# Kernel tuning notes

Measured on AMD Instinct MI355X. Metric: run time of the kernel, lower is better.

Reference implementation:

```python
"""Two layers of a hybrid diffusion / flow-matching backbone over latent tokens with a context prefix.

Inputs:
  x      (BATCH, SEQ, D_MODEL)      noisy latent tokens on a grid (row = t // GRID_W, col = t % GRID_W)
  c      (BATCH, D_MODEL)           per-sample conditioning vector (timestep + pooled condition)
  ctx    (BATCH, CTX_LEN, D_MODEL)  un-noised context tokens (prefix of the same trunk)
  c_ctx  (D_MODEL,)                 learned constant modulation vector for context tokens
  per-layer weights stacked on a leading DEPTH axis.
Output: latent stream (BATCH, SEQ, D_MODEL).

Each layer: sandwich RMSNorm + adaLN modulation around ONE parallel mixer sub-layer whose single
combined input projection feeds four token mixers (short gated conv, multi-head latent attention,
2-D neighbourhood attention, Fourier mixing), each widened with a SiLU gate path, projected to
D_MODEL, merged by per-channel sigmoid gates and passed through one output projection.
"""
import jax, jax.numpy as jnp
from jax import lax
import numpy as np

D_MODEL = 2048
BATCH = 4
SEQ = 2048
DEPTH = 2

GRID_W = 64
CTX_LEN = 256
CONV_W = 1024
CONV_K = 3
MLA_HEADS = 8
MLA_NOPE = 128
MLA_ROPE = 64
MLA_V = 128
Q_LORA = 512
KV_LORA = 256
MLA_W = MLA_HEADS * MLA_V
MLA_SCALE = (MLA_NOPE + MLA_ROPE) ** -0.5
NA_HEADS = 16
NA_HD = 64
NA_W = NA_HEADS * NA_HD
NA_KH = 8
NA_KW = 16
NA_SCALE = NA_HD ** -0.5
FNET_GROUPS = 4
FNET_GW = 256
FNET_W = FNET_GROUPS * FNET_GW

N_BRANCH = 4
Q_BLOCK = 128
ROPE_THETA = 10000.0
EPS = 1e-6
IN_WIDTHS = (KV_LORA + MLA_ROPE, NA_W, NA_W, Q_LORA, NA_W, CONV_W, CONV_W, CONV_W, FNET_W,
             CONV_W, MLA_W, NA_W, FNET_W, N_BRANCH * D_MODEL)
KV_COLS = KV_LORA + MLA_ROPE + 2 * NA_W
N_IN = sum(IN_WIDTHS)


def _split(h, widths):
    offs = np.cumsum(widths)[:-1].tolist()
    return jnp.split(h, offs, axis=-1)


def _rmsnorm(x, g):
    xf = x.astype(jnp.float32)
    y = xf * lax.rsqrt(jnp.mean(xf * xf, axis=-1, keepdims=True) + EPS)
    return (y * g.astype(jnp.float32)).astype(x.dtype)


def _heads(t, h, d):
    return t.reshape(t.shape[0], t.shape[1], h, d)


def _axial_rope(x):
    n = x.shape[1]
    nf = MLA_ROPE // 4
    t = jnp.arange(n, dtype=jnp.int32)
    pos = jnp.stack([t // GRID_W, t % GRID_W], axis=-1).astype(jnp.float32)
    inv = ROPE_THETA ** (-jnp.arange(nf, dtype=jnp.float32) / nf)
    ang = pos[:, :, None] * inv
    cos = jnp.cos(ang)[None, :, None]
    sin = jnp.sin(ang)[None, :, None]
    xr = x.astype(jnp.float32).reshape(x.shape[:-1] + (2, 2, nf))
    a, b = xr[..., 0, :], xr[..., 1, :]
    out = jnp.stack([a * cos - b * sin, a * sin + b * cos], axis=-2)
    return out.reshape(x.shape).astype(x.dtype)


def _dense_attention(q, k, v, scale):
    b, s, h, d = q.shape
    nb = s // Q_BLOCK
    qb = q.reshape(b, nb, Q_BLOCK, h, d).swapaxes(0, 1)

    def one(qi):
        sc = jnp.einsum('bqhd,bkhd->bhqk', qi, k, preferred_element_type=jnp.float32) * scale
        p = jax.nn.softmax(sc, axis=-1).astype(v.dtype)
        return jnp.einsum('bhqk,bkhv->bqhv', p, v)

    out = lax.map(one, qb)
    return out.swapaxes(0, 1).reshape(b, s, h, v.shape[-1])


def _neighbourhood_attention(q, k, v, kc, vc, rpb):
    b, s, h, d = q.shape
    rows = s // GRID_W
    kh = min(NA_KH, rows)
    kw = NA_KW
    qg = q.reshape(b, rows, GRID_W, h, d).swapaxes(0, 1)
    kg = k.reshape(b, rows, GRID_W, h, d)
    vg = v.reshape(b, rows, GRID_W, h, d)
    row_start = jnp.clip(jnp.arange(rows, dtype=jnp.int32) - kh // 2, 0, rows - kh)
    cols = jnp.arange(GRID_W, dtype=jnp.int32)
    col_idx = jnp.clip(cols - kw // 2, 0, GRID_W - kw)[:, None] + jnp.arange(kw, dtype=jnp.int32)
    col_off = col_idx - cols[:, None] + (NA_KW - 1)

    def one(args):
        r, qr = args
        rs = row_start[r]
        kn = lax.dynamic_slice_in_dim(kg, rs, kh, axis=1)[:, :, col_idx]
        vn = lax.dynamic_slice_in_dim(vg, rs, kh, axis=1)[:, :, col_idx]
        row_off = rs + jnp.arange(kh, dtype=jnp.int32) - r + (NA_KH - 1)
        bias = rpb[:, row_off[None, :, None], col_off[:, None, :]].astype(jnp.float32)
        s_nb = jnp.einsum('bchd,bicjhd->bhcij', qr, kn, preferred_element_type=jnp.float32) * NA_SCALE + bias
        s_cx = jnp.einsum('bchd,bkhd->bhck', qr, kc, preferred_element_type=jnp.float32) * NA_SCALE
        logits = jnp.concatenate([s_nb.reshape(b, h, GRID_W, kh * kw), s_cx], axis=-1)
        p = jax.nn.softmax(logits, axis=-1).astype(v.dtype)
        p_nb = p[..., :kh * kw].reshape(b, h, GRID_W, kh, kw)
        p_cx = p[..., kh * kw:]
        return (jnp.einsum('bhcij,bicjhd->bchd', p_nb, vn)
                + jnp.einsum('bhck,bkhd->bchd', p_cx, vc))

    out = lax.map(one, (jnp.arange(rows, dtype=jnp.int32), qg))
    return out.swapaxes(0, 1).reshape(b, s, h * d)


def _short_conv(z, w):
    return lax.conv_general_dilated(z, w.astype(z.dtype)[:, None, :], (1,),
                                    [(CONV_K // 2, CONV_K // 2)],
                                    dimension_numbers=('NWC', 'WIO', 'NWC'),
                                    feature_group_count=z.shape[-1])


def _fourier(v):
    b, n, _ = v.shape
    f = jnp.fft.fft2(v.astype(jnp.float32).reshape(b, n, FNET_GROUPS, FNET_GW), axes=(1, 3), norm='ortho')
    return f.real.reshape(b, n, FNET_W).astype(v.dtype)


def _mla_kv(h, g_kv, w_ukv, rotate):
    b, n, _ = h.shape
    c_kv, k_r = _split(h, (KV_LORA, MLA_ROPE))
    kv = (_rmsnorm(c_kv, g_kv) @ w_ukv).reshape(b, n, MLA_HEADS, MLA_NOPE + MLA_V)
    k_nope, v = _split(kv, (MLA_NOPE, MLA_V))
    k_r = k_r[:, :, None, :]
    if rotate:
        k_r = _axial_rope(k_r)
    k = jnp.concatenate([k_nope, jnp.broadcast_to(k_r, (b, n, MLA_HEADS, MLA_ROPE))], axis=-1)
    return k, v


def _mla_q(h, g_q, w_uq, rotate):
    b, n, _ = h.shape
    q = (_rmsnorm(h, g_q) @ w_uq).reshape(b, n, MLA_HEADS, MLA_NOPE + MLA_ROPE)
    q_nope, q_r = _split(q, (MLA_NOPE, MLA_ROPE))
    if rotate:
        q_r = _axial_rope(q_r)
    return jnp.concatenate([q_nope, q_r], axis=-1)


def _combine(parts, mla_o, na_o, conv_w, w_p_conv, w_p_mla, w_p_na, w_p_fnet, w_out):
    cb, cc, cx, fv, g_cv, g_ml, g_na, g_fn, mg = parts[5:]
    conv_o = cb * _short_conv(cc * cx, conv_w)
    fn_o = _fourier(fv)
    b, n, _ = mg.shape
    gates = jax.nn.sigmoid(mg).reshape(b, n, N_BRANCH, D_MODEL)
    branches = ((conv_o, g_cv, w_p_conv), (mla_o, g_ml, w_p_mla), (na_o, g_na, w_p_na), (fn_o, g_fn, w_p_fnet))
    m = gates[:, :, 0] * ((conv_o * jax.nn.silu(g_cv)) @ w_p_conv)
    for i in range(1, N_BRANCH):
        o, g, w = branches[i]
        m = m + gates[:, :, i] * ((o * jax.nn.silu(g)) @ w)
    return m @ w_out


def _layer(xc, xl, c, c_ctx, g_pre, g_post, w_ada, b_ada, w_in, g_q, g_kv, w_uq, w_ukv,
           conv_w, na_rpb, w_p_conv, w_p_mla, w_p_na, w_p_fnet, w_out, ctx_out):
    shl, scl, gtl = jnp.split(jax.nn.silu(c) @ w_ada + b_ada, 3, axis=-1)
    shc, scc, gtc = jnp.split(jax.nn.silu(c_ctx) @ w_ada + b_ada, 3, axis=-1)
    ul = _rmsnorm(xl, g_pre) * (1 + scl[:, None]) + shl[:, None]
    uc = _rmsnorm(xc, g_pre) * (1 + scc) + shc
    b, s, _ = xl.shape

    pl = _split(ul @ w_in, IN_WIDTHS)
    if ctx_out:
        pc = _split(uc @ w_in, IN_WIDTHS)
    else:
        pc = _split(uc @ w_in[:, :KV_COLS], IN_WIDTHS[:3])

    kc_m, vc_m = _mla_kv(pc[0], g_kv, w_ukv, False)
    kc_n = _heads(pc[1], NA_HEADS, NA_HD)
    vc_n = _heads(pc[2], NA_HEADS, NA_HD)

    kl_m, vl_m = _mla_kv(pl[0], g_kv, w_ukv, True)
    ql_m = _mla_q(pl[3], g_q, w_uq, True)
    mla_l = _dense_attention(ql_m, jnp.concatenate([kc_m, kl_m], axis=1),
                             jnp.concatenate([vc_m, vl_m], axis=1), MLA_SCALE).reshape(b, s, MLA_W)
    na_l = _neighbourhood_attention(_heads(pl[4], NA_HEADS, NA_HD), _heads(pl[1], NA_HEADS, NA_HD),
                                    _heads(pl[2], NA_HEADS, NA_HD), kc_n, vc_n, na_rpb)
    yl = _combine(pl, mla_l, na_l, conv_w, w_p_conv, w_p_mla, w_p_na, w_p_fnet, w_out)
    xl_new = xl + gtl[:, None] * _rmsnorm(yl, g_post)

    if not ctx_out:
        return None, xl_new
    qc_m = _mla_q(pc[3], g_q, w_uq, False)
    mla_c = _dense_attention(qc_m, kc_m, vc_m, MLA_SCALE).reshape(xc.shape[0], xc.shape[1], MLA_W)
    na_c = _dense_attention(_heads(pc[4], NA_HEADS, NA_HD), kc_n, vc_n, NA_SCALE).reshape(xc.shape[0], xc.shape[1], NA_W)
    yc = _combine(pc, mla_c, na_c, conv_w, w_p_conv, w_p_mla, w_p_na, w_p_fnet, w_out)
    xc_new = xc + gtc * _rmsnorm(yc, g_post)
    return xc_new, xl_new


def setup_inputs(seed: int = 0) -> dict:
    key = jax.random.key(seed)
    ks = jax.random.split(key, 20)

    def nrm(k, shape, scale):
        return jax.random.normal(k, shape, jnp.float32) * scale

    return {
        'x': nrm(ks[0], (BATCH, SEQ, D_MODEL), 1.0),
        'c': nrm(ks[1], (BATCH, D_MODEL), 1.0),
        'ctx': nrm(ks[2], (BATCH, CTX_LEN, D_MODEL), 1.0),
        'c_ctx': nrm(ks[3], (D_MODEL,), 1.0),
        'g_pre': 1.0 + nrm(ks[4], (DEPTH, D_MODEL), 0.05),
        'g_post': 1.0 + nrm(ks[5], (DEPTH, D_MODEL), 0.05),
        'w_ada': nrm(ks[6], (DEPTH, D_MODEL, 3 * D_MODEL), 0.5 * D_MODEL ** -0.5),
        'b_ada': nrm(ks[7], (DEPTH, 3 * D_MODEL), 0.02),
        'w_in': nrm(ks[8], (DEPTH, D_MODEL, N_IN), D_MODEL ** -0.5),
        'g_q': 1.0 + nrm(ks[9], (DEPTH, Q_LORA), 0.05),
        'g_kv': 1.0 + nrm(ks[10], (DEPTH, KV_LORA), 0.05),
        'w_uq': nrm(ks[11], (DEPTH, Q_LORA, MLA_HEADS * (MLA_NOPE + MLA_ROPE)), Q_LORA ** -0.5),
        'w_ukv': nrm(ks[12], (DEPTH, KV_LORA, MLA_HEADS * (MLA_NOPE + MLA_V)), KV_LORA ** -0.5),
        'conv_w': nrm(ks[13], (DEPTH, CONV_K, CONV_W), CONV_K ** -0.5),
        'na_rpb': nrm(ks[14], (DEPTH, NA_HEADS, 2 * NA_KH - 1, 2 * NA_KW - 1), 0.1),
        'w_p_conv': nrm(ks[15], (DEPTH, CONV_W, D_MODEL), CONV_W ** -0.5),
        'w_p_mla': nrm(ks[16], (DEPTH, MLA_W, D_MODEL), MLA_W ** -0.5),
        'w_p_na': nrm(ks[17], (DEPTH, NA_W, D_MODEL), NA_W ** -0.5),
        'w_p_fnet': nrm(ks[18], (DEPTH, FNET_W, D_MODEL), FNET_W ** -0.5),
        'w_out': nrm(ks[19], (DEPTH, D_MODEL, D_MODEL), D_MODEL ** -0.5),
    }


def reference(x, c, ctx, c_ctx, g_pre, g_post, w_ada, b_ada, w_in, g_q, g_kv, w_uq, w_ukv,
              conv_w, na_rpb, w_p_conv, w_p_mla, w_p_na, w_p_fnet, w_out):
    xl, xc = x, ctx
    for i in range(DEPTH):
        xc, xl = _layer(xc, xl, c, c_ctx, g_pre[i], g_post[i], w_ada[i], b_ada[i], w_in[i],
                        g_q[i], g_kv[i], w_uq[i], w_ukv[i], conv_w[i], na_rpb[i],
                        w_p_conv[i], w_p_mla[i], w_p_na[i], w_p_fnet[i], w_out[i],
                        i < DEPTH - 1)
    return xl
```

## Files before the change

### kernel.hip

```cpp
#include <hip/hip_runtime.h>
#include <hip/hip_cooperative_groups.h>
#include <cstdio>
#include <cstdint>
namespace cg = cooperative_groups;
#ifndef PROBE_DUP
#define PROBE_DUP -1
#endif

#define GAS __attribute__((address_space(1)))
typedef unsigned short bf16_t;
typedef GAS bf16_t gbf;
typedef GAS float gf32;
typedef GAS unsigned char gu8;
typedef float f32x4 __attribute__((ext_vector_type(4)));
typedef unsigned u32x4 __attribute__((ext_vector_type(4)));
typedef unsigned u32x2 __attribute__((ext_vector_type(2)));

constexpr int DM = 2048, NB = 4, SEQ = 2048, CTXL = 256, DEPTH = 2;
constexpr int NLAT = NB * SEQ, NCTX = NB * CTXL, NROW = NLAT + NCTX;
constexpr int N_IN = 20288, NP = 20480;
constexpr int PP = 12288 + 64;
constexpr int KP2 = DM + 64;
constexpr int KP1 = 1024 + 64;
constexpr int KP4 = 4096 + 64;
// ... 367 lines not shown
    static constexpr bool PERM = true, CHAIN = false;
    gbf* P; int row0; gbf* NK; gbf* NV; gbf* NQ; gbf* MG;
    __device__ __forceinline__ EpiInProj z(int) const { return *this; }
    __device__ __forceinline__ void operator()(int row, int col, f32x4 a, f32x4 b) const {
        if (col >= C_MG) {
#pragma unroll
            for (int i = 0; i < 4; ++i) { a[i] = sigmoidf_(fminf(fmaxf(a[i], -30.f), 30.f)); b[i] = sigmoidf_(fminf(fmaxf(b[i], -30.f), 30.f)); }
        } else if (col >= C_GCV) {
#pragma unroll
            for (int i = 0; i < 4; ++i) { a[i] = siluf_(a[i]); b[i] = siluf_(b[i]); }
        } else if (col >= C_NAQ && col < C_CB) { a = a * NASCALE; b = b * NASCALE; }
        const int r = row0 + row;
        if (col >= C_MG) { const int cc = col - C_MG; __builtin_nontemporal_store(pk8(a, b), (GAS u32x4*)(MG + mg_off(cc >> 11, r, cc & 2047))); }
        else if (col >= C_NAK && col < C_CB && !(col >= C_QL && col < C_NAQ)) {
            const int sel = (col < C_NAV) ? 0 : (col < C_QL) ? 1 : 2, cc = (col < C_NAV) ? col - C_NAK : (col < C_QL) ? col - C_NAV : col - C_NAQ;
            __builtin_nontemporal_store(pk8(a, b), (GAS u32x4*)(NK + (size_t)sel * ((WS_NV - WS_NK) / 2) + hm_row(r, cc >> 6, 16) * 64 + (cc & 63)));
        } else __builtin_nontemporal_store(pk8(a, b), (GAS u32x4*)(P + (size_t)r * PP + col));
    }
};
struct EpiInProjC1 {
    static constexpr bool PERM = true, CHAIN = false;
    gbf* P; gbf* NK; gbf* KM; gf32* SSQ;
    __device__ __forceinline__ EpiInProjC1 z(int) const { return *this; }
    __device__ __forceinline__ void operator()(int row, int col, f32x4 a, f32x4 b) const {
        const int r = NLAT + row;
        if (col < 256) {
            *(GAS u32x4*)(P + (size_t)r * PP + col) = pk8(a, b);
            float s = a[0] * a[0] + a[1] * a[1] + a[2] * a[2] + a[3] * a[3] + b[0] * b[0] + b[1] * b[1] + b[2] * b[2] + b[3] * b[3];
            s += __shfl_xor(s, 16); s += __shfl_xor(s, 32);
            if ((col & 31) == 0) SSQ[(size_t)row * 8 + (col >> 5)] = s;
        } else if (col < 512) {
            if (col < 320) { const u32x4 v = pk8(a, b);
#pragma unroll
                for (int h = 0; h < 8; ++h) *(GAS u32x4*)(KM + hm_row(r, h, 8) * 192 + 128 + (col - 256)) = v; }
        } else {
            const int sel = (col < C_NAV) ? 0 : 1, cc = (col < C_NAV) ? col - C_NAK : col - C_NAV;
            *(GAS u32x4*)(NK + (size_t)sel * ((WS_NV - WS_NK) / 2) + hm_row(r, cc >> 6, 16) * 64 + (cc & 63)) = pk8(a, b);
        }
    }
};
struct EpiKvUp {
    static constexpr bool PERM = true, CHAIN = false;
    gbf* KM; gbf* VM; const gf32* rstd; int row0;
    __device__ __forceinline__ EpiKvUp z(int) const { return *this; }
    __device__ __forceinline__ void operator()(int row, int col, f32x4 a, f32x4 b) const {
        const int r = row0 + row, h = col >> 8, jj = col & 255; const float s = rstd[r];
        const size_t hr = hm_row(r, h, 8); gbf* p = (jj < 128) ? KM + hr * 192 + jj : VM + hr * 128 + (jj - 128);
        *(GAS u32x4*)p = pk8(a * s, b * s);
    }
};
struct EpiQUp {
    static constexpr bool PERM = false, CHAIN = false;
    gbf* QM; const gf32* rstd; const gf32* rope; int row0;
    __device__ __forceinline__ EpiQUp z(int) const { return *this; }
    __device__ __forceinline__ void operator()(int row, int col, f32x4 a, f32x4 b) const {
        const int r = row0 + row, h = col / 192, jj = col - h * 192; const float s = rstd[r] * QSCALE;
        a = a * s; b = b * s;
        if (jj >= 128 && r < NLAT) {
            const int t = r & (SEQ - 1), e = jj - 128, pos = (e < 32) ? (t >> 6) : (t & 63), f0 = e & 15;
            const gf32* rp = rope + (pos * 16 + f0) * 2;
#pragma unroll
            for (int i = 0; i < 4; ++i) { const float c = rp[2 * i], sn = rp[2 * i + 1]; const float x = a[i], y = b[i]; a[i] = x * c - y * sn; b[i] = x * sn + y * c; }
        }
        gbf* p = QM + hm_row(r, h, 8) * 192 + jj;
        *(GAS u32x2*)p = pk4(a); *(GAS u32x2*)(p + 16) = pk4(b);
    }
};
struct EpiF1 {
    static constexpr bool PERM = true, CHAIN = false;
    gbf* GT; int S; int g;
    __device__ __forceinline__ EpiF1 z(int zz) const { return EpiF1{GT + (size_t)(zz >> 2) * 1024 * 2 * S, S, zz & 3}; }
    __device__ __forceinline__ void operator()(int row, int col, f32x4 a, f32x4 b) const {
        *(GAS u32x4*)(GT + (size_t)(g * 256 + (row & 255)) * (2 * S) + (row >> 8) * S + col) = pk8(a, b);
    }
};
struct EpiF2 {
    static constexpr bool PERM = true, CHAIN = false;
    gbf* AB; const gbf* P; int row0; int zrows;
    __device__ __forceinline__ EpiF2 z(int zz) const { return EpiF2{AB, P, row0 + zz * zrows, zrows}; }
    __device__ __forceinline__ void operator()(int row, int col, f32x4 a, f32x4 b) const {
        const size_t r = (size_t)(row0 + row);
        f32x4 ga, gb; unpk8(*(const GAS u32x4*)(P + r * PP + C_GFN + col), ga, gb);
        *(GAS u32x4*)(AB + r * ABW + 3072 + col) = pk8(a * ga, b * gb);
    }
};
struct EpiBranch {
    static constexpr bool PERM = true, CHAIN = false;
    gf32* MF; gbf* MB; const gbf* P; int i; int row0;
    __device__ __forceinline__ EpiBranch z(int) const { return *this; }
    __device__ __forceinline__ void operator()(int row, int col, f32x4 a, f32x4 b) const {
        const size_t r = (size_t)(row0 + row);
        f32x4 ga, gb; unpk8(*(const GAS u32x4*)(P + r * PP + C_MG + i * DM + col), ga, gb);
        gf32* m = MF + r * DM + col;
        f32x4 va = a * ga, vb = b * gb;
        if (i > 0) { va += *(const GAS f32x4*)m; vb += *(const GAS f32x4*)(m + 4); }
        if (i < 3) { *(GAS f32x4*)m = va; *(GAS f32x4*)(m + 4) = vb; }
        else *(GAS u32x4*)(MB + r * DM + col) = pk8(va, vb);
    }
};
struct EpiChain {
    static constexpr bool PERM = true, CHAIN = true;
    gbf* MB; const gbf* P; int row0;
    __device__ __forceinline__ EpiChain z(int) const { return *this; }
    __device__ __forceinline__ void chain(int row, int col, f32x4& a, f32x4& b, int zz) const {
        const size_t r = (size_t)(row0 + row);
        if (zz < 3) {
            f32x4 ga, gb, ha, hb; unpk8(__builtin_nontemporal_load((const GAS u32x4*)(P + mg_off(zz, (int)r, col))), ga, gb); unpk8(__builtin_nontemporal_load((const GAS u32x4*)(P + mg_off(zz + 1, (int)r, col))), ha, hb);
#pragma unroll
            for (int i = 0; i < 4; ++i) { a[i] *= ga[i] * __builtin_amdgcn_rcpf(ha[i]); b[i] *= gb[i] * __builtin_amdgcn_rcpf(hb[i]); }
        } else {
            f32x4 ga, gb; unpk8(__builtin_nontemporal_load((const GAS u32x4*)(P + mg_off(3, (int)r, col))), ga, gb);
            *(GAS u32x4*)(MB + r * KP2 + col) = pk8(a * ga, b * gb);
        }
    }
};
struct EpiOut {
    static constexpr bool PERM = true, CHAIN = false;
    gf32* Y; int row0;
    __device__ __forceinline__ EpiOut z(int) const { return *this; }
    __device__ __forceinline__ void operator()(int row, int col, f32x4 a, f32x4 b) const {
        gf32* p = Y + (size_t)(row0 + row) * DM + col; *(GAS f32x4*)p = a; *(GAS f32x4*)(p + 4) = b;
    }
};

struct EpiC2 {
    gbf* KM; gbf* VM; gbf* QM; gbf* GT; gbf* GTC; const gf32* RKV; const gf32* RQ; const gf32* rope; const gf32* SSQ;
    __device__ __forceinline__ void apply(const fg::UnitM& u, int row, int col, f32x4 a, f32x4 b) const {
        if (u.job == 0) {
            const int h = col >> 8, jj = col & 255; float s;
            if (SSQ != nullptr && row >= NLAT) { const f32x4 s0 = *(const GAS f32x4*)(SSQ + (size_t)(row - NLAT) * 8), s1 = *(const GAS f32x4*)(SSQ + (size_t)(row - NLAT) * 8 + 4);
                s = rsqrtf(((s0[0] + s0[1]) + (s0[2] + s0[3]) + (s1[0] + s1[1]) + (s1[2] + s1[3])) * (1.0f / 256.0f) + EPS); }
            else s = RKV[row];
            const size_t hr = hm_row(row, h, 8); gbf* p = (jj < 128) ? KM + hr * 192 + jj : VM + hr * 128 + (jj - 128);
            *(GAS u32x4*)p = pk8(a * s, b * s);
        } else if (u.job == 1) {
            const int h = col / 192, jj = col - h * 192; const float s = RQ[row] * QSCALE;
            a = a * s; b = b * s;
            if (jj >= 128 && row < NLAT) {
                const int t = row & (SEQ - 1), e = jj - 128, pos = (e < 32) ? (t >> 6) : (t & 63), f0 = e & 15; const bool second = (e & 16) != 0;
                const gf32* rp = rope + (pos * 16 + f0) * 2;
                const f32x4 cs0 = *(const GAS f32x4*)rp, cs1 = *(const GAS f32x4*)(rp + 4), cs2 = *(const GAS f32x4*)(rp + 8), cs3 = *(const GAS f32x4*)(rp + 12);
                const float cc[8] = {cs0[0], cs0[2], cs1[0], cs1[2], cs2[0], cs2[2], cs3[0], cs3[2]}, ss[8] = {cs0[1], cs0[3], cs1[1], cs1[3], cs2[1], cs2[3], cs3[1], cs3[3]};
#pragma unroll
                for (int i = 0; i < 4; ++i) { const float ya = __shfl_xor(a[i], 32), yb = __shfl_xor(b[i], 32);
                    a[i] = second ? (ya * ss[i] + a[i] * cc[i]) : (a[i] * cc[i] - ya * ss[i]);
                    b[i] = second ? (yb * ss[4 + i] + b[i] * cc[4 + i]) : (b[i] * cc[4 + i] - yb * ss[4 + i]); }
            }
            *(GAS u32x4*)(QM + hm_row(row, h, 8) * 192 + jj) = pk8(a, b);
        } else {
            const int S_ = (u.job == 2) ? SEQ : CTXL, ld_ = (u.job == 2) ? KP4 : 2 * CTXL; gbf* G_ = (u.job == 2) ? GT : GTC; const int bb = u.z >> 2, g = u.z & 3;
            *(GAS u32x4*)(G_ + (size_t)bb * 1024 * ld_ + (size_t)(g * 256 + (row & 255)) * ld_ + (row >> 8) * S_ + col) = pk8(a, b);
        }
    }
};
struct SchedC2 {
    const gbf* P; const gbf* WukvT; const gbf* WuqT; const gbf* DC; int nq_tiles, n3, G, c;
    __device__ __forceinline__ bool next(int i, fg::UnitM& u) const {
        int L = i * G + c; const int n0 = (NROW / 256) * 8, n1 = nq_tiles * 6, n2 = 16 * 2 * 8;
        if (L < n0) { u.job = 0; u.pm = L >> 3; u.pn = L & 7; u.z = 0; u.lda = PP; u.ldb = 256; u.nt = 4;
            u.A = (const GAS char*)(P + (size_t)u.pm * 256 * PP + C_CKV); u.B = (const GAS char*)(WukvT + (size_t)u.pn * 256 * 256); return true; }
        L -= n0;
        if (L < n1) { u.job = 1; u.pm = L / 6; u.pn = L % 6; u.z = 0; u.lda = PP; u.ldb = 512; u.nt = 8;
            u.A = (const GAS char*)(P + (size_t)u.pm * 256 * PP + C_QL); u.B = (const GAS char*)(WuqT + (size_t)u.pn * 256 * 512); return true; }
        L -= n1;
        if (L < n2) { u.job = 2; u.z = L >> 4; u.pm = (L >> 3) & 1; u.pn = L & 7; u.lda = 256; u.ldb = PP; u.nt = 4;
            u.A = (const GAS char*)(DC + (size_t)u.pm * 256 * 256); u.B = (const GAS char*)(P + ((size_t)(u.z >> 2) * SEQ + (size_t)u.pn * 256) * PP + C_FV + (u.z & 3) * 256); return true; }
// ... 366 lines not shown
            P0 = __builtin_amdgcn_mfma_f32_32x32x16_bf16(b0_, qr[d0], P0, 0, 0, 0); P1 = __builtin_amdgcn_mfma_f32_32x32x16_bf16(b1_, qr[d0], P1, 0, 0, 0); } } while (0)
#define FP_PV(t) do { const int vb_ = vbase + ((t) % S) * VB; pv_one<NCB, 0>(o[0], vb_, pa0, pa1, pa2, pa3); pv_one<NCB, 1>(o[1], vb_, pa0, pa1, pa2, pa3); \
        if constexpr (NCB == 4) { pv_one<NCB, 2>(o[2], vb_, pa0, pa1, pa2, pa3); pv_one<NCB, 3>(o[3], vb_, pa0, pa1, pa2, pa3); } } while (0)
#define FP_RESC(a) do { if (__any((a) < 1.f)) { if (hi == 0) wsf[r32] = (a); asm volatile("s_waitcnt lgkmcnt(0)" ::: "memory"); \
        _Pragma("unroll") for (int dd = 0; dd < NCB; ++dd) _Pragma("unroll") for (int r = 0; r < 16; ++r) o[dd][r] *= wsf[crow(r, hi)]; } } while (0)
#define FP_ENDWAIT(j) do { if ((j) + DK < NT) wait_barn<WSTEADY>(); else wait_barn<0>(); } while (0)
#define FP_STEP(C0, C1, alC, Pv0, Pv1, alP, j) do { \
        if ((j) + DK < NT) FP_DMAK((j) + DK); \
        if ((j) + DVV < NT) FP_DMAV((j) + DVV); \
        __builtin_amdgcn_sched_barrier(0); \
        const bool actC_ = FP_ACT(j); \
        if (actC_) { FP_QKT(C0, C1, j); } \
        FP_FSM(Pv0, Pv1, alP, varP); __builtin_amdgcn_sched_barrier(0); \
        if (actP) { FP_PV((j) - 1); } \
        const int varC_ = FP_VAR(j); \
        if (actC_) { FP_PSM(C0, C1, alC, j, varC_); FP_RESC(alC); } \
        else { _Pragma("unroll") for (int r = 0; r < 16; ++r) { C0[r] = 0.f; C1[r] = -30000.f; } alC = 1.f; }     \
        actP = actC_; varP = varC_; \
        FP_ENDWAIT(j); } while (0)
    f32x16 pA0, pA1, pB0, pB1; float alA = 1.f, alB = 1.f; bf16x8 pa0, pa1, pa2, pa3;
    wait_barn<WSTEADY>();
    if (DK < NT) FP_DMAK(DK);
    if (DVV < NT) FP_DMAV(DVV);
    bool actP = FP_ACT(0);
    int varP = FP_VAR(0);
    if (actP) { FP_QKT(pA0, pA1, 0); FP_PSM(pA0, pA1, alA, 0, varP); }
    else {
#pragma unroll
        for (int r = 0; r < 16; ++r) { pA0[r] = 0.f; pA1[r] = -30000.f; } }
    FP_ENDWAIT(0);
    for (int j = 1; j + 1 < NT; j += 2) {
        FP_STEP(pB0, pB1, alB, pA0, pA1, alA, j);
        FP_STEP(pA0, pA1, alA, pB0, pB1, alB, j + 1);
    }
    FP_STEP(pB0, pB1, alB, pA0, pA1, alA, NT - 1);
    FP_FSM(pB0, pB1, alB, varP); __builtin_amdgcn_sched_barrier(0);
    if (actP) { FP_PV(NT - 1); }
    if (hi == 0) wsf[32 + r32] = l_reg;
    wait_barn<0>();
    {
        constexpr int RS = DV + 8, CPR = DV / 8, NCHL = 32 * CPR / 64;
        LAS bf16_t* st = (LAS bf16_t*)(lds + wid * (32 * RS * 2));
        const gbf* Gw = d.G + (size_t)wrow0 * d.ldg + hl * DV; gbf* Ow = d.O + (size_t)wrow0 * d.ldo + hl * DV;
        u32x4 gv[NCHL];
#pragma unroll
        for (int i = 0; i < NCHL; ++i) { const int idx = i * 64 + lane, row = idx / CPR, cc = idx % CPR; gv[i] = *(const GAS u32x4*)(Gw + (size_t)row * d.ldg + cc * 8); }
#pragma unroll
        for (int r = 0; r < 16; ++r) { const float rl = __builtin_amdgcn_rcpf(wsf[32 + crow(r, hi)]);
#pragma unroll
            for (int dd = 0; dd < NCB; ++dd) st[crow(r, hi) * RS + dd * 32 + r32] = (bf16_t)f2bf(o[dd][r] * rl); }
        asm volatile("s_waitcnt lgkmcnt(0)" ::: "memory");
#pragma unroll
        for (int i = 0; i < NCHL; ++i) { const int idx = i * 64 + lane, row = idx / CPR, cc = idx % CPR;
            f32x4 va, vb, ga, gb; unpk8(*(const LAS u32x4*)(st + row * RS + cc * 8), va, vb); unpk8(gv[i], ga, gb);
            *(GAS u32x4*)(Ow + (size_t)row * d.ldo + cc * 8) = pk8(va * ga, vb * gb); }
    }
    asm volatile("s_waitcnt lgkmcnt(0)\n\ts_barrier" ::: "memory");
#undef FP_ROW
#undef FP_ACT
#undef FP_VAR
#undef FP_PSM
#undef FP_FSM
#undef FP_DMAK
#undef FP_DMAV
#undef FP_QKT
#undef FP_PV
#undef FP_RESC
#undef FP_ENDWAIT
#undef FP_STEP
}
}

__device__ __forceinline__ void phase_attn_fast(const Params& p, int l, unsigned char* lds_, int gid, int G) {
    LAS unsigned char* lds = (LAS unsigned char*)lds_;
    gu8* ws = wsb();
    const gbf* P = (const gbf*)(ws + WS_P); const gbf* KM = (const gbf*)(ws + WS_KM); const gbf* VM = (const gbf*)(ws + WS_VM); const gbf* QM = (const gbf*)(ws + WS_QM);
    const gbf* NK = (const gbf*)(ws + WS_NK); const gbf* NV = (const gbf*)(ws + WS_NV); const gbf* NQ = (const gbf*)(ws + WS_NQ);
    gbf* AB = (gbf*)(ws + WS_AB);
    const gf32* rpb = pin(I_RPB) + (size_t)l * 16 * 15 * 31;
    const int vcu = (G % 8 == 0) ? (gid % 8) * (G / 8) + gid / 8 : gid;
    const bool split = (l == 0 && G == 256); const int a = gid - 32;
    __syncthreads();
    if (split && gid < 32) { weight_transposes(lds_, TR_PER_L, 2 * TR_PER_L, gid * NWAVES + (tid_op() >> 6), 32 * NWAVES); __syncthreads(); return; }
    const int m_first = split ? (a % 8) * 28 + a / 8 : vcu, m_step = split ? (a < 32 ? 224 + a - m_first : 256) : G;
    for (int rep = 0; rep < (PROBE_DUP == 50 ? 2 : 1); ++rep)
    for (int u = m_first; u < NB * 8 * 8; u += m_step) { const int b = u >> 6, h = (u >> 3) & 7, qb = u & 7; const size_t q0 = (size_t)b * SEQ + qb * 256;
        const int lat0 = (b * 8 + h) * SEQ, ctx0 = NB * 8 * SEQ + (b * 8 + h) * CTXL;
        fa::Desc d{QM + (size_t)(lat0 + qb * 256) * 192, 192, KM, 192, VM, 128, ctx0, 4, lat0, 36, P + q0 * PP + C_GML + h * 128, PP, AB + q0 * ABW + 1024 + h * 128, ABW, 0, 0, nullptr, 0, 0};
        fa::unit_pipe<192, 128, 0, 3>(lds, d); }
    const bool upper = gid >= G / 2; const int nac = upper ? gid - G / 2 : gid, nacu = (G % 16 == 0) ? (nac % 8) * (G / 16) + nac / 8 : nac;
    const int xc = ((a - 32) % 8) * 16 + (a - 32) / 8;
    const int n_first = split ? (a < 32 ? 128 : a < 160 ? xc / 2 : 64 + (a - 160)) : nacu, n_step = split ? 128 : G / 2;
    const int n_lo = split ? (a < 160 ? (xc & 1) * 2 : 0) : (upper ? 0 : 3), n_hi = split ? (a < 160 ? (xc & 1) * 2 + 2 : 4) : (upper ? 3 : 4);
    for (int rep = 0; rep < (PROBE_DUP == 51 ? 2 : 1); ++rep)
    for (int u4 = n_first; u4 < NB * 16 * 2; u4 += n_step) for (int u = u4 * 4 + n_lo; u < u4 * 4 + n_hi; ++u) {
        const int b = u >> 7, h0 = ((u >> 5) & 3) * 4, r = u & 31, rs = min(max(r - 4, 0), 24); const size_t q0 = (size_t)b * SEQ + r * 64;
        const int lat0 = (b * 16 + h0) * SEQ, ctx0 = NB * 16 * SEQ + (b * 16 + h0) * CTXL;
        fa::Desc d{NQ + (size_t)(lat0 + r * 64) * 64, 64, NK, 64, NV, 64, lat0 + rs * 64, 8, ctx0, 12, P + q0 * PP + C_GNA + h0 * 64, PP, AB + q0 * ABW + 2048 + h0 * 64, ABW,
                   r, rs, rpb + h0 * 15 * 31, SEQ, CTXL};
        fa::unit_pipe<64, 64, 2, 2, 4>(lds, d); }
    if (l == 0) {
        const int x0 = split ? 192 : G / 2, x1 = split ? 192 : G / 2 + 32;
        for (int u = gid - x0; u >= 0 && u < NB * 8; u += G) { const int b = u >> 3, h = u & 7; const size_t q0 = (size_t)NLAT + b * CTXL; const int ctx0 = NB * 8 * SEQ + (b * 8 + h) * CTXL;
            fa::Desc d{QM + (size_t)ctx0 * 192, 192, KM, 192, VM, 128, ctx0, 4, 0, 4, P + q0 * PP + C_GML + h * 128, PP, AB + q0 * ABW + 1024 + h * 128, ABW, 0, 0, nullptr, 0, 0};
            fa::unit_pipe<192, 128, 0, 3>(lds, d); }
        for (int u = gid - x1; u >= 0 && u < NB * 16; u += G) { const int b = u >> 4, h = u & 15; const size_t q0 = (size_t)NLAT + b * CTXL; const int ctx0 = NB * 16 * SEQ + (b * 16 + h) * CTXL;
            fa::Desc d{NQ + (size_t)ctx0 * 64, 64, NK, 64, NV, 64, ctx0, 4, 0, 4, P + q0 * PP + C_GNA + h * 64, PP, AB + q0 * ABW + 2048 + h * 64, ABW, 0, 0, nullptr, 0, 0};
            fa::unit_pipe<64, 64, 0, 4>(lds, d); }
    }
    __syncthreads();
}


#define XB_TMO      128
#define XB_XCNT(j)  (256  + 64 * (j))
#define XB_XSUB(j)  (1280 + 64 * (j))
#define XB_XGEN(j)  (2304 + 64 * (j))
#define XB_TOP      3328
#define XB_TOPGEN   3392
#define XCD_BAR_WORDS 3456
#define XB_SPIN_CAP (1u << 18)
__device__ __forceinline__ unsigned xb_ld(unsigned* p)              { return __hip_atomic_load(p, __ATOMIC_RELAXED, __HIP_MEMORY_SCOPE_AGENT); }
__device__ __forceinline__ unsigned xb_add(unsigned* p, unsigned v) { return __hip_atomic_fetch_add(p, v, __ATOMIC_RELAXED, __HIP_MEMORY_SCOPE_AGENT); }
__device__ __forceinline__ unsigned xb_xcc_id() { return (unsigned)__builtin_amdgcn_s_getreg((3 << 11) | 20) & 0xFu; }
#define XB_SPIN(cond, bar) do { unsigned _sp = 0; while (cond) { __builtin_amdgcn_s_sleep(1); \
    if ((++_sp & 255u) == 0u) { if (xb_ld(&(bar)[XB_TMO])) break; if (_sp > XB_SPIN_CAP) { atomicAdd(&(bar)[XB_TMO], 1u); break; } } } } while (0)
struct XcdBarrier { unsigned* bar; unsigned x; volatile LAS unsigned* st; };
__device__ __forceinline__ XcdBarrier xcd_barrier_post(unsigned* bar, volatile LAS unsigned* st) {
    XcdBarrier b; b.bar = bar; b.x = xb_xcc_id(); b.st = st;
    if (threadIdx.x == 0) (void)xb_add(&bar[XB_XCNT(b.x)], 1u);
    return b;
}
__device__ __forceinline__ void xcd_barrier_complete(unsigned* bar, unsigned x, unsigned& nloc, unsigned& nx) {
    const unsigned G = gridDim.x * gridDim.y * gridDim.z;
    unsigned sum, cnt, mine, sp = 0u;
    for (;;) {
        sum = 0u; cnt = 0u; mine = 0u;
#pragma unroll
        for (unsigned j = 0; j < 16; ++j) { const unsigned c = xb_ld(&bar[XB_XCNT(j)]); sum += c; cnt += (c > 0u) ? 1u : 0u; mine = (j == x) ? c : mine; }
        if (sum == G) break;
        __builtin_amdgcn_s_sleep(1);
        if ((++sp & 255u) == 0u) { if (xb_ld(&bar[XB_TMO])) break; if (sp > XB_SPIN_CAP) { atomicAdd(&bar[XB_TMO], 1u); break; } }
    }
    nloc = mine > 0u ? mine : 1u; nx = cnt > 0u ? cnt : 1u;
}
__device__ __forceinline__ void xcd_barrier(const XcdBarrier& b) {
    asm volatile("s_waitcnt vmcnt(0)" ::: "memory");
    __syncthreads();
    if (threadIdx.x == 0) {
        unsigned* bar = b.bar;
        __builtin_amdgcn_s_waitcnt(0);
        unsigned nloc = b.st[0], nx = b.st[1];
        if (nloc == 0u) { xcd_barrier_complete(bar, b.x, nloc, nx); b.st[0] = nloc; b.st[1] = nx; }
        const unsigned old = xb_add(&bar[XB_XSUB(b.x)], 1u);
        const unsigned gen = old / nloc;
        if (old + 1u == (gen + 1u) * nloc) {
            __builtin_amdgcn_fence(__ATOMIC_RELEASE, "agent");
            asm volatile("s_waitcnt vmcnt(0)" ::: "memory");
            const unsigned og = xb_add(&bar[XB_TOP], 1u);
            const unsigned tg = og / nx;
            if (og + 1u == (tg + 1u) * nx) xb_add(&bar[XB_TOPGEN], 1u);
            else XB_SPIN(xb_ld(&bar[XB_TOPGEN]) == tg, bar);
            __builtin_amdgcn_fence(__ATOMIC_ACQUIRE, "agent");
            xb_add(&bar[XB_XGEN(b.x)], 1u);
            asm volatile("s_waitcnt vmcnt(0)" ::: "memory");
        } else {
            XB_SPIN(xb_ld(&bar[XB_XGEN(b.x)]) == gen, bar);
            __builtin_amdgcn_fence(__ATOMIC_ACQUIRE, "agent");
            asm volatile("s_waitcnt vmcnt(0)" ::: "memory");
        }
    }
    __syncthreads();
}

#define WSB(off) (wsb() + (off))
__global__ void __launch_bounds__(NTHREADS, 2) fwd_megakernel(Params p) {
    extern __shared__ __attribute__((aligned(16))) unsigned char lds[];
    cg::grid_group grid = cg::this_grid();
    const int gid_ = blockIdx.x, G_ = gridDim.x;
    auto sop = [](int v) { asm volatile("" : "+s"(v)); return v; };
#define gid sop(gid_)
#define G sop(G_)

    { volatile LAS unsigned* st0 = (volatile LAS unsigned*)((LAS unsigned char*)lds + LDS_BYTES - 16); if (threadIdx.x < 4) st0[threadIdx.x] = 0u; __syncthreads(); }
    (void)xcd_barrier_post((unsigned*)(wsb() + WS_BAR), (volatile LAS unsigned*)((LAS unsigned char*)lds + LDS_BYTES - 16));
    if (wsb() == nullptr) grid.sync();
#define GSYNC() xcd_barrier(XcdBarrier{(unsigned*)(wsb() + WS_BAR), xb_xcc_id(), (volatile LAS unsigned*)((LAS unsigned char*)lds + LDS_BYTES - 16)})
    for (int rep = 0; rep < (PROBE_DUP == 0 ? 2 : 1); ++rep) { phase0(p, lds, gid, G); GSYNC(); }

    for (int rep = 0; rep < (PROBE_DUP == 1 ? 2 : 1); ++rep) { phase_uprep0(p, gid, G); GSYNC(); }
    for (int l = 0; l < DEPTH; ++l) {
        const int nq = (l == 0) ? NROW : NLAT;
        for (int rep = 0; rep < ((PROBE_DUP == 2 || PROBE_DUP == 3) ? 2 : 1); ++rep) {
            const gbf* WinT = (const gbf*)WSB(WS_WIN) + (size_t)l * NP * KP2; gbf* U = (gbf*)WSB(WS_U); gbf* P = (gbf*)WSB(WS_P);
            const EpiInProj E{P, 0, (gbf*)WSB(WS_NK), (gbf*)WSB(WS_NV), (gbf*)WSB(WS_NQ), (gbf*)WSB(WS_MG)};
            if (l == 0 && G == 256) {
                __syncthreads();
                { fg::SchedIn0 S{U, WinT, G, gid, 0, 11}; fg::gemm((LAS unsigned char*)lds, KP2, KP2, DM, S, E); }
                __syncthreads();
                GSYNC();
                if (gid < 64) { fg::SchedIn0 S{U, WinT, G, gid, 11, 12}; fg::gemm((LAS unsigned char*)lds, KP2, KP2, DM, S, E); __syncthreads(); }
                else phase_c1(p, l, NROW, gid - 64, G - 64);
                GSYNC();
            } else {
                gemm_run(lds, GemmJob{U, KP2, WinT, KP2, nq, NP, DM}, E, gid, G);
                GSYNC();
                if (l == 0) phase_c1(p, l, NROW, gid, G);
                else if (gid < 40) gemm_run(lds, GemmJob{(const gbf*)WSB(WS_U) + (size_t)NLAT * KP2, KP2, (const gbf*)WSB(WS_WIN) + (size_t)l * NP * KP2, KP2, NCTX, KVC_P, DM},
                                            EpiInProjC1{(gbf*)WSB(WS_P), (gbf*)WSB(WS_NK), (gbf*)WSB(WS_KM), (gf32*)WSB(WS_SSQ)}, gid, 40);
                else phase_c1(p, l, NLAT, gid - 40, G - 40);
                GSYNC();
            }
        }
        for (int rep = 0; rep < (PROBE_DUP == 4 ? 2 : 1); ++rep) {
            __syncthreads();
            { SchedC2 S{(const gbf*)WSB(WS_P), (const gbf*)WSB(WS_WUKV) + (size_t)l * 2048 * 256, (const gbf*)WSB(WS_WUQ) + (size_t)l * 1536 * 512, (const gbf*)WSB(WS_DC), nq / 256, l == 0 ? 32 : 0, G, gid};
              EpiC2 E{(gbf*)WSB(WS_KM), (gbf*)WSB(WS_VM), (gbf*)WSB(WS_QM), (gbf*)WSB(WS_GT), (gbf*)WSB(WS_GTC), (const gf32*)WSB(WS_RKV), (const gf32*)WSB(WS_RQ), (const gf32*)WSB(WS_ROPE), l == 1 ? (const gf32*)WSB(WS_SSQ) : (const gf32*)nullptr};
              fg::gemm_multi((LAS unsigned char*)lds, S, E); }
            __syncthreads();
            GSYNC();
        }
        for (int rep = 0; rep < (PROBE_DUP == 5 ? 2 : 1); ++rep) {
        phase_attn_fast(p, l, lds, gid, G);
        for (int rep2 = 0; rep2 < (PROBE_DUP == 52 ? 2 : 1); ++rep2)
        gemm_fast_z(lds, MapF2{(const gbf*)WSB(WS_DN), (const gbf*)WSB(WS_GT), KP4}, KP4, KP4, 2 * SEQ, SEQ / 256, 4, NB, EpiF2{(gbf*)WSB(WS_AB), (const gbf*)WSB(WS_P), 0, SEQ}, (l == 0 && G == 256) ? ((gid >= 64 && gid < 192) ? gid - 64 : -1) : (gid < G / 2 ? gid : -1), G / 2);
        if (l == 0) gemm_fast_z(lds, MapF2{(const gbf*)WSB(WS_DNC), (const gbf*)WSB(WS_GTC), 2 * CTXL}, 2 * CTXL, 2 * CTXL, 2 * CTXL, 1, 4, NB, EpiF2{(gbf*)WSB(WS_AB), (const gbf*)WSB(WS_P), NLAT, CTXL}, gid - (G == 256 ? 224 : G / 2 + 96), G);
        GSYNC();
        }
        const gbf* WpT = (const gbf*)WSB(WS_WP) + (size_t)l * 4 * 2048 * KP1; const gbf* WoT = (const gbf*)WSB(WS_WO) + (size_t)l * 2048 * KP2;
        const int NC = G / 8;
        for (int rep = 0; rep < (PROBE_DUP == 6 ? 2 : 1); ++rep) {
          __syncthreads();
          { fg::SchedBranch S{(const gbf*)WSB(WS_AB), WpT, NLAT / 256, DM / 256, G, gid, 0};
            fg::gemm((LAS unsigned char*)lds, ABW, KP1, 1024, S, EpiChain{(gbf*)WSB(WS_MB), (const gbf*)WSB(WS_MG), 0}); }
          __syncthreads();
          GSYNC();
        }
        for (int rep = 0; rep < (PROBE_DUP == 7 ? 2 : 1); ++rep) {
          if (l == 0) {
            __syncthreads();
            if (gid < NC) { fg::SchedBranch S{(const gbf*)WSB(WS_AB), WpT, NCTX / 256, DM / 256, NC, gid, NLAT / 256};
                            fg::gemm((LAS unsigned char*)lds, ABW, KP1, 1024, S, EpiChain{(gbf*)WSB(WS_MB), (const gbf*)WSB(WS_MG), NLAT}); }
            else { fg::Sched<fg::MapPlain> S{fg::MapPlain{(const gbf*)WSB(WS_MB), KP2, WoT, KP2}, NLAT / 256, DM / 256, 1, G - NC, gid - NC};
                   fg::gemm((LAS unsigned char*)lds, KP2, KP2, DM, S, EpiOut{(gf32*)WSB(WS_Y), 0}); }
            __syncthreads();
          } else gemm_run(lds, GemmJob{(const gbf*)WSB(WS_MB), KP2, WoT, KP2, NLAT, DM, DM}, EpiOut{(gf32*)WSB(WS_Y), 0}, gid, G);
          GSYNC();
        }
        for (int rep = 0; rep < (PROBE_DUP == 8 ? 2 : 1); ++rep) {
          if (l == 0) {
            if (gid < NC) gemm_run(lds, GemmJob{(const gbf*)WSB(WS_MB) + (size_t)NLAT * KP2, KP2, WoT, KP2, NCTX, DM, DM}, EpiOut{(gf32*)WSB(WS_Y), NLAT}, gid, NC);
            else phase_final(p, l, 0, NLAT, gid - NC, G - NC);
            GSYNC();
            phase_final(p, l, NLAT, NROW, gid, G);
            GSYNC();
          } else {
            phase_final(p, l, 0, NLAT, gid, G);
            if (rep + 1 < (PROBE_DUP == 8 ? 2 : 1)) GSYNC();
          }
        }
    }
}
#undef gid
#undef G

extern "C" void kernel_launch(void* const* d_in, const int* in_sizes, int n_in, void* d_out, int out_size, void* d_ws, size_t ws_size, hipStream_t stream) {
    static int grid_blocks = 0;
    if (grid_blocks == 0) {
        if (n_in != 20 || out_size != NLAT * DM || ws_size < WS_END) { fprintf(stderr, "kernel_launch: unexpected shapes (n_in %d out %d ws %zu, need ws >= %zu)\n", n_in, out_size, ws_size, (size_t)WS_END); grid_blocks = -1; return; }
        int dev = 0, cus = 0, per_cu = 0;
        hipGetDevice(&dev);
        hipDeviceGetAttribute(&cus, hipDeviceAttributeMultiprocessorCount, dev);
        if (hipFuncSetAttribute((const void*)fwd_megakernel, hipFuncAttributeMaxDynamicSharedMemorySize, LDS_BYTES) != hipSuccess) { fprintf(stderr, "kernel_launch: hipFuncSetAttribute failed\n"); grid_blocks = -1; return; }
        if (hipOccupancyMaxActiveBlocksPerMultiprocessor(&per_cu, (const void*)fwd_megakernel, NTHREADS, LDS_BYTES) != hipSuccess || per_cu < 1) { fprintf(stderr, "kernel_launch: occupancy query failed (%d)\n", per_cu); grid_blocks = -1; return; }
        grid_blocks = cus;
        fprintf(stderr, "kernel_launch: cus %d per_cu %d grid %d\n", cus, per_cu, grid_blocks);
    }
    if (grid_blocks < 0) return;
    if (hipMemsetAsync((char*)d_ws + WS_BAR, 0, 16384, stream) != hipSuccess) { fprintf(stderr, "kernel_launch: hipMemsetAsync of the barrier words failed\n"); return; }
    Params p{};
    for (int i = 0; i < 20; ++i) p.in[i] = (const gf32*)d_in[i];
    p.out = (gf32*)d_out; p.ws = (gu8*)d_ws;
    void* args[] = {&p};
    hipError_t e = hipLaunchCooperativeKernel((const void*)fwd_megakernel, dim3(grid_blocks), dim3(NTHREADS), args, LDS_BYTES, stream);
    if (e != hipSuccess) fprintf(stderr, "kernel_launch: cooperative launch failed: %s (grid %d)\n", hipGetErrorString(e), grid_blocks);
}
```

Before: 2.753 ms.

## Exploit real-DFT conjugate symmetry to halve Fourier GEMM rows and rebalance NA work

Result: no change. 2.736 ms (-0.6%).

```diff
diff --git a/kernel.hip b/kernel.hip
--- a/kernel.hip
+++ b/kernel.hip
@@ -473,6 +473,28 @@
         const size_t r = (size_t)(row0 + row);
         f32x4 ga, gb; unpk8(*(const GAS u32x4*)(P + r * PP + C_GFN + col), ga, gb);
         *(GAS u32x4*)(AB + r * ABW + 3072 + col) = pk8(a * ga, b * gb);
+    }
+};
+struct EpiF2M {
+    static constexpr bool PERM = true, CHAIN = false;
+    gbf* AB; const gbf* P; int row0; int zrows;
+    __device__ __forceinline__ EpiF2M z(int zz) const { return EpiF2M{AB, P, row0 + zz * zrows, zrows}; }
+    __device__ __forceinline__ void operator()(int row, int col, f32x4 a, f32x4 b) const {
+        const size_t r = (size_t)(row0 + row);
+        f32x4 ga, gb; unpk8(*(const GAS u32x4*)(P + r * PP + C_GFN + col), ga, gb);
+        *(GAS u32x4*)(AB + r * ABW + 3072 + col) = pk8(a * ga, b * gb);
+        if (row != 0) {
+            const size_t rm = (size_t)(row0 + SEQ - row); const int gbase = col & ~255, c = col & 255;
+            const int cA = gbase + 248 - c, cB = gbase + ((256 - c) & 255);
+            f32x4 xa, xb, ya, yb; unpk8(*(const GAS u32x4*)(P + rm * PP + C_GFN + cA), xa, xb); unpk8(*(const GAS u32x4*)(P + rm * PP + C_GFN + cB), ya, yb);
+            gbf* o = AB + rm * ABW + 3072;
+            *(GAS unsigned short*)(o + cA + 1) = (unsigned short)f2bf(b[3] * xa[1]);
+            *(GAS unsigned*)(o + cA + 2) = pk2(b[2] * xa[2], b[1] * xa[3]);
+            *(GAS unsigned*)(o + cA + 4) = pk2(b[0] * xb[0], a[3] * xb[1]);
+            *(GAS unsigned*)(o + cA + 6) = pk2(a[2] * xb[2], a[1] * xb[3]);
+            *(GAS unsigned short*)(o + cB) = (unsigned short)f2bf(a[0] * ya[0]);
+            (void)yb;
+        }
     }
 };
 struct EpiBranch {
@@ -1005,25 +1027,37 @@
     const bool split = (l == 0 && G == 256); const int a = gid - 32;
     __syncthreads();
     if (split && gid < 32) { weight_transposes(lds_, TR_PER_L, 2 * TR_PER_L, gid * NWAVES + (tid_op() >> 6), 32 * NWAVES); __syncthreads(); return; }
+    {
+        const int tid = tid_op(), lane = tid & 63, off = split ? 32 : 0;
+        const gbf* GT = (const gbf*)(ws + WS_GT);
+        for (int t = (gid - off) * NWAVES + (tid >> 6); t < NB * 1024; t += (G - off) * NWAVES) {
+            const int b = t >> 10, ch = t & 1023; const gbf* gr = GT + ((size_t)b * 1024 + ch) * KP4;
+            float acc = 0.f;
+#pragma unroll
+            for (int jj = 0; jj < 4; ++jj) { f32x4 va, vb; unpk8(*(const GAS u32x4*)(gr + lane * 8 + 512 * jj), va, vb); acc += (va[0] - va[1]) + (va[2] - va[3]) + (vb[0] - vb[1]) + (vb[2] - vb[3]); }
+            acc = wave_sum(acc) * 0.02209708691207961f;
+            if (lane == 0) { const size_t r = (size_t)b * SEQ + SEQ / 2; const float g = bf2f(P[r * PP + C_GFN + ch]); AB[r * ABW + 3072 + ch] = (bf16_t)f2bf(acc * g); }
+        }
+    }
     const int m_first = split ? (a % 8) * 28 + a / 8 : vcu, m_step = split ? (a < 32 ? 224 + a - m_first : 256) : G;
     for (int rep = 0; rep < (PROBE_DUP == 50 ? 2 : 1); ++rep)
     for (int u = m_first; u < NB * 8 * 8; u += m_step) { const int b = u >> 6, h = (u >> 3) & 7, qb = u & 7; const size_t q0 = (size_t)b * SEQ + qb * 256;
         const int lat0 = (b * 8 + h) * SEQ, ctx0 = NB * 8 * SEQ + (b * 8 + h) * CTXL;
         fa::Desc d{QM + (size_t)(lat0 + qb * 256) * 192, 192, KM, 192, VM, 128, ctx0, 4, lat0, 36, P + q0 * PP + C_GML + h * 128, PP, AB + q0 * ABW + 1024 + h * 128, ABW, 0, 0, nullptr, 0, 0};
         fa::unit_pipe<192, 128, 0, 3>(lds, d); }
-    const bool upper = gid >= G / 2; const int nac = upper ? gid - G / 2 : gid, nacu = (G % 16 == 0) ? (nac % 8) * (G / 16) + nac / 8 : nac;
-    const int xc = ((a - 32) % 8) * 16 + (a - 32) / 8;
-    const int n_first = split ? (a < 32 ? 128 : a < 160 ? xc / 2 : 64 + (a - 160)) : nacu, n_step = split ? 128 : G / 2;
-    const int n_lo = split ? (a < 160 ? (xc & 1) * 2 : 0) : (upper ? 0 : 3), n_hi = split ? (a < 160 ? (xc & 1) * 2 + 2 : 4) : (upper ? 3 : 4);
+    int na_b, na_e, na_st;
+    if (G != 256) { na_b = gid; na_e = NB * 16 * 8; na_st = G; }
+    else if (split) { na_b = (a >= 96) ? (a - 96) * 4 : 0; na_e = (a >= 96) ? na_b + 4 : 0; na_st = 1; }
+    else { na_b = gid < 64 ? 0 : gid < 192 ? (gid - 64) * 3 : 384 + (gid - 192) * 2; na_e = gid < 64 ? 0 : gid < 192 ? na_b + 3 : na_b + 2; na_st = 1; }
     for (int rep = 0; rep < (PROBE_DUP == 51 ? 2 : 1); ++rep)
-    for (int u4 = n_first; u4 < NB * 16 * 2; u4 += n_step) for (int u = u4 * 4 + n_lo; u < u4 * 4 + n_hi; ++u) {
+    for (int u = na_b; u < na_e; u += na_st) {
         const int b = u >> 7, h0 = ((u >> 5) & 3) * 4, r = u & 31, rs = min(max(r - 4, 0), 24); const size_t q0 = (size_t)b * SEQ + r * 64;
         const int lat0 = (b * 16 + h0) * SEQ, ctx0 = NB * 16 * SEQ + (b * 16 + h0) * CTXL;
         fa::Desc d{NQ + (size_t)(lat0 + r * 64) * 64, 64, NK, 64, NV, 64, lat0 + rs * 64, 8, ctx0, 12, P + q0 * PP + C_GNA + h0 * 64, PP, AB + q0 * ABW + 2048 + h0 * 64, ABW,
                    r, rs, rpb + h0 * 15 * 31, SEQ, CTXL};
         fa::unit_pipe<64, 64, 2, 2, 4>(lds, d); }
     if (l == 0) {
-        const int x0 = split ? 192 : G / 2, x1 = split ? 192 : G / 2 + 32;
+        const int x0 = split ? 64 : G / 2, x1 = split ? 64 : G / 2 + 32;
         for (int u = gid - x0; u >= 0 && u < NB * 8; u += G) { const int b = u >> 3, h = u & 7; const size_t q0 = (size_t)NLAT + b * CTXL; const int ctx0 = NB * 8 * SEQ + (b * 8 + h) * CTXL;
             fa::Desc d{QM + (size_t)ctx0 * 192, 192, KM, 192, VM, 128, ctx0, 4, 0, 4, P + q0 * PP + C_GML + h * 128, PP, AB + q0 * ABW + 1024 + h * 128, ABW, 0, 0, nullptr, 0, 0};
             fa::unit_pipe<192, 128, 0, 3>(lds, d); }
@@ -1146,8 +1180,9 @@
         for (int rep = 0; rep < (PROBE_DUP == 5 ? 2 : 1); ++rep) {
         phase_attn_fast(p, l, lds, gid, G);
         for (int rep2 = 0; rep2 < (PROBE_DUP == 52 ? 2 : 1); ++rep2)
-        gemm_fast_z(lds, MapF2{(const gbf*)WSB(WS_DN), (const gbf*)WSB(WS_GT), KP4}, KP4, KP4, 2 * SEQ, SEQ / 256, 4, NB, EpiF2{(gbf*)WSB(WS_AB), (const gbf*)WSB(WS_P), 0, SEQ}, (l == 0 && G == 256) ? ((gid >= 64 && gid < 192) ? gid - 64 : -1) : (gid < G / 2 ? gid : -1), G / 2);
-        if (l == 0) gemm_fast_z(lds, MapF2{(const gbf*)WSB(WS_DNC), (const gbf*)WSB(WS_GTC), 2 * CTXL}, 2 * CTXL, 2 * CTXL, 2 * CTXL, 1, 4, NB, EpiF2{(gbf*)WSB(WS_AB), (const gbf*)WSB(WS_P), NLAT, CTXL}, gid - (G == 256 ? 224 : G / 2 + 96), G);
+        gemm_fast_z(lds, MapF2{(const gbf*)WSB(WS_DN), (const gbf*)WSB(WS_GT), KP4}, KP4, KP4, 2 * SEQ, SEQ / 512, 4, NB, EpiF2M{(gbf*)WSB(WS_AB), (const gbf*)WSB(WS_P), 0, SEQ},
+                    (G != 256) ? (gid < 64 ? gid : -1) : (l == 0) ? ((gid >= 64 && gid < 128) ? gid - 64 : -1) : (gid < 64 ? gid : -1), 64);
+        if (l == 0) gemm_fast_z(lds, MapF2{(const gbf*)WSB(WS_DNC), (const gbf*)WSB(WS_GTC), 2 * CTXL}, 2 * CTXL, 2 * CTXL, 2 * CTXL, 1, 4, NB, EpiF2{(gbf*)WSB(WS_AB), (const gbf*)WSB(WS_P), NLAT, CTXL}, gid - (G == 256 ? 96 : G / 2 + 96), G);
         GSYNC();
         }
         const gbf* WpT = (const gbf*)WSB(WS_WP) + (size_t)l * 4 * 2048 * KP1; const gbf* WoT = (const gbf*)WSB(WS_WO) + (size_t)l * 2048 * KP2;
```
